# Performance work log

Hardware: AMD Instinct MI355X
Metric: run time of the kernel (lower is better)

## Reference

```python
import jax
import jax.numpy as jnp
from jax import lax

D_MODEL = 2048
BATCH = 2
SEQ = 4096
DEPTH = 2
DEC_BATCH = 4
DEC_SEQ = 2048

GRID_W = 64
PLE_DIM = 256
D_FF = 4 * D_MODEL
ROPE_THETA = 10000.0
EPS = 1e-6

MLA_HEADS = 8
MLA_NOPE = 128
MLA_ROPE = 64
MLA_QK = MLA_NOPE + MLA_ROPE
MLA_V = 128
Q_LORA = 512
KV_LORA = 256
MLA_QBLOCK = 128

NA_HEADS = 8
NA_HEAD_DIM = 128
NA_KH_MAX = 8
NA_KW = 16

SWA_HEADS = 16
SWA_KV_HEADS = 4
SWA_HEAD_DIM = 128
SWA_WINDOW = 128
SWA_BLOCK = 128

EVEN_IN = Q_LORA + KV_LORA + MLA_ROPE + 3 * NA_HEADS * NA_HEAD_DIM
EVEN_MIX = MLA_HEADS * MLA_V + NA_HEADS * NA_HEAD_DIM
ODD_IN = (SWA_HEADS + 2 * SWA_KV_HEADS) * SWA_HEAD_DIM
ODD_MIX = SWA_HEADS * SWA_HEAD_DIM
N_EVEN = (DEPTH + 1) // 2
N_ODD = DEPTH // 2


def rms_norm(x, g):
    xf = x.astype(jnp.float32)
    y = xf * lax.rsqrt(jnp.mean(xf * xf, axis=-1, keepdims=True) + EPS)
    return (y * g.astype(jnp.float32)).astype(x.dtype)


def rope_tables(T, dim):
    inv_freq = 1.0 / (ROPE_THETA ** (jnp.arange(0, dim, 2, dtype=jnp.float32) / dim))
    ang = jnp.arange(T, dtype=jnp.float32)[:, None] * inv_freq[None, :]
    return jnp.cos(ang), jnp.sin(ang)


def apply_rope(x, cos, sin):
    half = x.shape[-1] // 2
    x1, x2 = x[..., :half], x[..., half:]
    c = cos[:, None, :].astype(x.dtype)
    s = sin[:, None, :].astype(x.dtype)
    return jnp.concatenate([x1 * c - x2 * s, x2 * c + x1 * s], axis=-1)


def mla_attention(q_lat, kv_lat, k_rope, q_a_norm, w_q_b, kv_a_norm, w_kv_b,
                  q_nope_norm, q_rope_norm, k_nope_norm, k_rope_norm):
    B, T, _ = q_lat.shape
    q = (rms_norm(q_lat, q_a_norm) @ w_q_b).reshape(B, T, MLA_HEADS, MLA_QK)
    kv = (rms_norm(kv_lat, kv_a_norm) @ w_kv_b).reshape(B, T, MLA_HEADS, MLA_NOPE + MLA_V)
    cos, sin = rope_tables(T, MLA_ROPE)
    q_nope = rms_norm(q[..., :MLA_NOPE], q_nope_norm)
    q_rope = apply_rope(rms_norm(q[..., MLA_NOPE:], q_rope_norm), cos, sin)
    k_nope = rms_norm(kv[..., :MLA_NOPE], k_nope_norm)
    v = kv[..., MLA_NOPE:]
    k_r = apply_rope(rms_norm(k_rope, k_rope_norm)[:, :, None, :], cos, sin)[:, :, 0, :]
    scale = MLA_QK ** -0.5
    nb = T // MLA_QBLOCK
    qn_blocks = q_nope.reshape(B, nb, MLA_QBLOCK, MLA_HEADS, MLA_NOPE).transpose(1, 0, 2, 3, 4)
    qr_blocks = q_rope.reshape(B, nb, MLA_QBLOCK, MLA_HEADS, MLA_ROPE).transpose(1, 0, 2, 3, 4)

    def attend_block(blk):
        qn, qr = blk
        s = jnp.einsum('bqhd,bkhd->bhqk', qn, k_nope) + jnp.einsum('bqhd,bkd->bhqk', qr, k_r)
        p = jax.nn.softmax(s.astype(jnp.float32) * scale, axis=-1).astype(v.dtype)
        return jnp.einsum('bhqk,bkhd->bqhd', p, v)

    o = lax.map(attend_block, (qn_blocks, qr_blocks))
    return o.transpose(1, 0, 2, 3, 4).reshape(B, T, MLA_HEADS * MLA_V)


def neighbourhood_attention(q, k, v, rpb):
    B, T, H, dh = q.shape
    rows = T // GRID_W
    kh = min(NA_KH_MAX, rows)
    col = jnp.arange(GRID_W)
    c_start = jnp.clip(col - NA_KW // 2, 0, GRID_W - NA_KW)
    kcol = c_start[:, None] + jnp.arange(NA_KW)[None, :]
    dc_idx = kcol - col[:, None] + (NA_KW - 1)
    scale = dh ** -0.5
    q_rows = q.reshape(B, rows, GRID_W, H, dh).transpose(1, 0, 2, 3, 4)

    def row_block(args):
        r, q_row = args
        r_start = jnp.clip(r - kh // 2, 0, rows - kh)
        krow = r_start + jnp.arange(kh)
        idx = krow[None, :, None] * GRID_W + kcol[:, None, :]
        kg = k[:, idx]
        vg = v[:, idx]
        dr_idx = krow - r + (NA_KH_MAX - 1)
        bias = rpb[:, dr_idx[None, :, None], dc_idx[:, None, :]]
        s = jnp.einsum('bwhd,bwijhd->bhwij', q_row, kg).astype(jnp.float32) * scale
        s = s + bias[None].astype(jnp.float32)
        p = jax.nn.softmax(s.reshape(B, H, GRID_W, kh * NA_KW), axis=-1)
        p = p.reshape(B, H, GRID_W, kh, NA_KW).astype(v.dtype)
        return jnp.einsum('bhwij,bwijhd->bwhd', p, vg)

    o = lax.map(row_block, (jnp.arange(rows), q_rows))
    return o.transpose(1, 0, 2, 3, 4).reshape(B, T, H * dh)


def sliding_window_attention(q, k, v, sinks):
    B, T, H, dh = q.shape
    hkv = k.shape[2]
    G = H // hkv
    nb = T // SWA_BLOCK
    qb = q.reshape(B, nb, SWA_BLOCK, hkv, G, dh)
    pad = ((0, 0), (SWA_BLOCK, SWA_BLOCK), (0, 0), (0, 0))
    kp = jnp.pad(k, pad).reshape(B, nb + 2, SWA_BLOCK, hkv, dh)
    vp = jnp.pad(v, pad).reshape(B, nb + 2, SWA_BLOCK, hkv, dh)
    kw = jnp.concatenate([kp[:, :-2], kp[:, 1:-1], kp[:, 2:]], axis=2)
    vw = jnp.concatenate([vp[:, :-2], vp[:, 1:-1], vp[:, 2:]], axis=2)
    qpos = jnp.arange(T).reshape(nb, SWA_BLOCK)
    kpos = (jnp.arange(nb)[:, None] - 1) * SWA_BLOCK + jnp.arange(3 * SWA_BLOCK)[None, :]
    mask = ((jnp.abs(qpos[:, :, None] - kpos[:, None, :]) <= SWA_WINDOW)
            & (kpos[:, None, :] >= 0) & (kpos[:, None, :] < T))
    scale = dh ** -0.5
    s = jnp.einsum('bnqkgd,bnskd->bnkgqs', qb, kw).astype(jnp.float32) * scale
    s = jnp.where(mask[None, :, None, None], s, -jnp.inf)
    sink = jnp.broadcast_to(sinks.astype(jnp.float32).reshape(hkv, G)[None, None, :, :, None, None],
                            s.shape[:-1] + (1,))
    p = jax.nn.softmax(jnp.concatenate([s, sink], axis=-1), axis=-1)[..., :-1]
    o = jnp.einsum('bnkgqs,bnskd->bnqkgd', p.astype(v.dtype), vw)
    return o.reshape(B, T, H * dh)


def even_mixer(h, w_in, q_a_norm, w_q_b, kv_a_norm, w_kv_b, q_nope_norm, q_rope_norm,
               k_nope_norm, k_rope_norm, na_q_norm, na_k_norm, na_rpb, w_out):
    B, T, _ = h.shape
    z = h @ w_in
    o1 = Q_LORA
    o2 = o1 + KV_LORA
    o3 = o2 + MLA_ROPE
    na_w = NA_HEADS * NA_HEAD_DIM
    o4 = o3 + na_w
    o5 = o4 + na_w
    mla_out = mla_attention(z[..., :o1], z[..., o1:o2], z[..., o2:o3], q_a_norm, w_q_b,
                            kv_a_norm, w_kv_b, q_nope_norm, q_rope_norm, k_nope_norm, k_rope_norm)
    nq = rms_norm(z[..., o3:o4].reshape(B, T, NA_HEADS, NA_HEAD_DIM), na_q_norm)
    nk = rms_norm(z[..., o4:o5].reshape(B, T, NA_HEADS, NA_HEAD_DIM), na_k_norm)
    nv = z[..., o5:].reshape(B, T, NA_HEADS, NA_HEAD_DIM)
    na_out = neighbourhood_attention(nq, nk, nv, na_rpb)
    return jnp.concatenate([mla_out, na_out], axis=-1) @ w_out


def odd_mixer(h, w_in, q_norm, k_norm, sinks, w_out):
    B, T, _ = h.shape
    z = h @ w_in
    nq = SWA_HEADS * SWA_HEAD_DIM
    nkv = SWA_KV_HEADS * SWA_HEAD_DIM
    q = rms_norm(z[..., :nq].reshape(B, T, SWA_HEADS, SWA_HEAD_DIM), q_norm)
    k = rms_norm(z[..., nq:nq + nkv].reshape(B, T, SWA_KV_HEADS, SWA_HEAD_DIM), k_norm)
    v = z[..., nq + nkv:].reshape(B, T, SWA_KV_HEADS, SWA_HEAD_DIM)
    cos, sin = rope_tables(T, SWA_HEAD_DIM)
    q = apply_rope(q, cos, sin)
    k = apply_rope(k, cos, sin)
    return sliding_window_attention(q, k, v, sinks) @ w_out


def squared_relu_mlp(h, w_up, w_down):
    a = jax.nn.relu(h @ w_up)
    return (a * a) @ w_down


def per_layer_embedding(x, p_i, w_gate, w_proj, g):
    return jax.nn.sigmoid(x @ w_gate) * rms_norm(p_i @ w_proj, g)


def setup_inputs(seed: int = 0) -> dict:
    key = jax.random.key(seed)
    ks = list(jax.random.split(key, 40))

    def nrm(shape, scale):
        return jax.random.normal(ks.pop(), shape, jnp.float32) * scale

    def gain(shape):
        return 1.0 + 0.1 * jax.random.normal(ks.pop(), shape, jnp.float32)

    D = D_MODEL
    return {
        'x_prompt': nrm((BATCH, SEQ, D), 1.0),
        'x_sample': nrm((DEC_BATCH, DEC_SEQ, D), 1.0),
        'p_prompt': nrm((DEPTH, BATCH, SEQ, PLE_DIM), 1.0),
        'p_sample': nrm((DEPTH, DEC_BATCH, DEC_SEQ, PLE_DIM), 1.0),
        'attn_norm': gain((DEPTH, D)),
        'mlp_norm': gain((DEPTH, D)),
        'w_up': nrm((DEPTH, D, D_FF), D ** -0.5),
        'w_down': nrm((DEPTH, D_FF, D), D_FF ** -0.5),
        'ple_gate': nrm((DEPTH, D, D), D ** -0.5),
        'ple_proj': nrm((DEPTH, PLE_DIM, D), PLE_DIM ** -0.5),
        'ple_norm': gain((DEPTH, D)),
        'ev_w_in': nrm((N_EVEN, D, EVEN_IN), D ** -0.5),
        'mla_q_a_norm': gain((N_EVEN, Q_LORA)),
        'mla_w_q_b': nrm((N_EVEN, Q_LORA, MLA_HEADS * MLA_QK), Q_LORA ** -0.5),
        'mla_kv_a_norm': gain((N_EVEN, KV_LORA)),
        'mla_w_kv_b': nrm((N_EVEN, KV_LORA, MLA_HEADS * (MLA_NOPE + MLA_V)), KV_LORA ** -0.5),
        'mla_q_nope_norm': gain((N_EVEN, MLA_NOPE)),
        'mla_q_rope_norm': gain((N_EVEN, MLA_ROPE)),
        'mla_k_nope_norm': gain((N_EVEN, MLA_NOPE)),
        'mla_k_rope_norm': gain((N_EVEN, MLA_ROPE)),
        'na_q_norm': gain((N_EVEN, NA_HEAD_DIM)),
        'na_k_norm': gain((N_EVEN, NA_HEAD_DIM)),
        'na_rpb': nrm((N_EVEN, NA_HEADS, 2 * NA_KH_MAX - 1, 2 * NA_KW - 1), 0.5),
        'ev_w_out': nrm((N_EVEN, EVEN_MIX, D), EVEN_MIX ** -0.5),
        'od_w_in': nrm((N_ODD, D, ODD_IN), D ** -0.5),
        'swa_q_norm': gain((N_ODD, SWA_HEAD_DIM)),
        'swa_k_norm': gain((N_ODD, SWA_HEAD_DIM)),
        'swa_sinks': nrm((N_ODD, SWA_HEADS), 1.0),
        'od_w_out': nrm((N_ODD, ODD_MIX, D), ODD_MIX ** -0.5),
    }


def reference(x_prompt, x_sample, p_prompt, p_sample, attn_norm, mlp_norm, w_up, w_down,
              ple_gate, ple_proj, ple_norm, ev_w_in, mla_q_a_norm, mla_w_q_b, mla_kv_a_norm,
              mla_w_kv_b, mla_q_nope_norm, mla_q_rope_norm, mla_k_nope_norm, mla_k_rope_norm,
              na_q_norm, na_k_norm, na_rpb, ev_w_out, od_w_in, swa_q_norm, swa_k_norm,
              swa_sinks, od_w_out):
    def run(x, p):
        for i in range(DEPTH):
            j = i // 2
            h = rms_norm(x, attn_norm[i])
            if i % 2 == 0:
                mix = even_mixer(h, ev_w_in[j], mla_q_a_norm[j], mla_w_q_b[j], mla_kv_a_norm[j],
                                 mla_w_kv_b[j], mla_q_nope_norm[j], mla_q_rope_norm[j],
                                 mla_k_nope_norm[j], mla_k_rope_norm[j], na_q_norm[j],
                                 na_k_norm[j], na_rpb[j], ev_w_out[j])
            else:
                mix = odd_mixer(h, od_w_in[j], swa_q_norm[j], swa_k_norm[j], swa_sinks[j],
                                od_w_out[j])
            x = x + mix
            x = x + squared_relu_mlp(rms_norm(x, mlp_norm[i]), w_up[i], w_down[i])
            x = x + per_layer_embedding(x, p[i], ple_gate[i], ple_proj[i], ple_norm[i])
        return x

    y_prompt = run(x_prompt, p_prompt)
    y_sample = run(x_sample, p_sample)
    return (y_prompt, y_sample)
```

## Files before the change

kernel.hip:

```cpp
#include <hip/hip_runtime.h>
#include <hip/hip_cooperative_groups.h>
#include <cstdio>
namespace cg = cooperative_groups;

#define LAS __attribute__((address_space(3)))
typedef unsigned short bf16_t;
typedef short bf16x8 __attribute__((ext_vector_type(8)));
typedef float f32x4 __attribute__((ext_vector_type(4)));
typedef float f32x16 __attribute__((ext_vector_type(16)));
typedef unsigned u32x4 __attribute__((ext_vector_type(4)));
typedef unsigned u32x2 __attribute__((ext_vector_type(2)));

constexpr int M = 16384, D = 2048, DFF = 8192;
constexpr int EV_IN = 3904, EV_INP = 4096, OD_IN = 3072;
constexpr float EPS = 1e-6f;
constexpr float LOG2E = 1.4426950408889634f;
constexpr int NTHREADS = 512, NWAVES = 8;
constexpr int LDS_BYTES = 136 * 1024;
#ifndef ONLY
#define ONLY 0xffffffff
#endif
#define PH(b) (((ONLY) >> (b)) & 1u)
#ifndef REP_CONV
#define REP_CONV 1
// ... 417 lines not shown
}

__device__ __forceinline__ void transpose_item(const float* W, int K, int N, bf16_t* WT, LAS float* scr, int item, int lane, const float* gk) {
    const int nblk = N / 64, kb = item / nblk, nb = item % nblk, k0 = 64 * kb, n0 = 64 * nb;
    f32x4 v[16];
#pragma unroll
    for (int i = 0; i < 16; ++i) { const int kk = 4 * i + (lane >> 4); v[i] = *(const f32x4*)(W + (size_t)(k0 + kk) * N + n0 + 4 * (lane & 15)); }
    if (gk) {
#pragma unroll
        for (int i = 0; i < 16; ++i) v[i] *= gk[k0 + 4 * i + (lane >> 4)]; }
#pragma unroll
    for (int i = 0; i < 16; ++i) { LAS float* d = scr + (4 * i + (lane >> 4)) * 65 + 4 * (lane & 15); d[0] = v[i][0]; d[1] = v[i][1]; d[2] = v[i][2]; d[3] = v[i][3]; }
    asm volatile("s_waitcnt lgkmcnt(0)" ::: "memory");
    const int c = lane & 7;
#pragma unroll
    for (int j = 0; j < 8; ++j) { const int n = (lane >> 3) + 8 * j; const LAS float* s = scr + (8 * c) * 65 + n;
        u32x4 o; o.x = cvt_pk_bf16(s[0 * 65], s[1 * 65]); o.y = cvt_pk_bf16(s[2 * 65], s[3 * 65]); o.z = cvt_pk_bf16(s[4 * 65], s[5 * 65]); o.w = cvt_pk_bf16(s[6 * 65], s[7 * 65]);
        *(u32x4*)(WT + (size_t)(n0 + n) * K + k0 + 8 * c) = o; }
    asm volatile("s_waitcnt lgkmcnt(0)" ::: "memory");
}
__device__ __forceinline__ void convert_matrix(const float* W, int K, int N, bf16_t* WT, LAS float* scr, int gw, int ngw, int lane, const float* gk = nullptr) {
    const int nitems = (K / 64) * (N / 64);
    for (int it = gw; it < nitems; it += ngw) transpose_item(W, K, N, WT, scr, it, lane, gk);
}

__device__ __forceinline__ void norm_row(const float* xrow, const float* g, bf16_t* orow, float* xcopy, int lane) {
    f32x4 v[8]; float s = 0.f;
#pragma unroll
    for (int j = 0; j < 4; ++j) { v[2 * j] = ((const f32x4*)xrow)[2 * (lane + 64 * j)]; v[2 * j + 1] = ((const f32x4*)xrow)[2 * (lane + 64 * j) + 1]; }
#pragma unroll
    for (int j = 0; j < 8; ++j) s += (v[j][0] * v[j][0] + v[j][1] * v[j][1]) + (v[j][2] * v[j][2] + v[j][3] * v[j][3]);
    if (xcopy) {
#pragma unroll
        for (int j = 0; j < 4; ++j) { ((f32x4*)xcopy)[2 * (lane + 64 * j)] = v[2 * j]; ((f32x4*)xcopy)[2 * (lane + 64 * j) + 1] = v[2 * j + 1]; } }
    const float rinv = 1.0f / sqrtf(wave_sum(s) * (1.f / D) + EPS);
#pragma unroll
    for (int j = 0; j < 4; ++j) { const f32x4 g0 = ((const f32x4*)g)[2 * (lane + 64 * j)], g1 = ((const f32x4*)g)[2 * (lane + 64 * j) + 1]; const f32x4 a = v[2 * j], c = v[2 * j + 1];
        u32x4 w; w.x = cvt_pk_bf16(a[0] * rinv * g0[0], a[1] * rinv * g0[1]); w.y = cvt_pk_bf16(a[2] * rinv * g0[2], a[3] * rinv * g0[3]);
        w.z = cvt_pk_bf16(c[0] * rinv * g1[0], c[1] * rinv * g1[1]); w.w = cvt_pk_bf16(c[2] * rinv * g1[2], c[3] * rinv * g1[3]);
        ((u32x4*)orow)[lane + 64 * j] = w; }
}
__device__ __forceinline__ float rinv_row_bf16(const bf16_t* erow, int lane) {
    float s = 0.f;
#pragma unroll
    for (int j = 0; j < 4; ++j) { const u32x4 w = ((const u32x4*)erow)[lane + 64 * j];
        const float a0 = bflo(w.x), a1 = bfhi(w.x), a2 = bflo(w.y), a3 = bfhi(w.y), a4 = bflo(w.z), a5 = bfhi(w.z), a6 = bflo(w.w), a7 = bfhi(w.w);
        s += (a0 * a0 + a1 * a1) + (a2 * a2 + a3 * a3) + (a4 * a4 + a5 * a5) + (a6 * a6 + a7 * a7); }
    return 1.0f / sqrtf(wave_sum(s) * (1.f / D) + EPS);
}
__device__ __forceinline__ void conv_p_row(const float* prow, bf16_t* orow, int lane) {
    const f32x4 v = ((const f32x4*)prow)[lane]; u32x2 w; w.x = cvt_pk_bf16(v[0], v[1]); w.y = cvt_pk_bf16(v[2], v[3]); ((u32x2*)orow)[lane] = w;
}

__device__ __forceinline__ void vt_item(LAS unsigned char* lds, const bf16_t* src, int sstride, bf16_t* vt_rows, int tok0) {
    int tid = threadIdx.x; asm volatile("" : "+v"(tid));
    constexpr int TROW = 272;
#pragma unroll
    for (int i = 0; i < 2; ++i) { const int cid = tid + i * 512, row = cid >> 4, cc = cid & 15;
        const u32x4 v = *(const u32x4*)(src + (size_t)row * sstride + cc * 8);
        *(LAS u32x4*)(lds + row * TROW + cc * 16) = v; }
    __syncthreads();
#pragma unroll
    for (int i = 0; i < 2; ++i) { const int wid2 = tid + i * 512, d = wid2 >> 3, ck = wid2 & 7;
        unsigned short e[8];
#pragma unroll
        for (int j = 0; j < 8; ++j) { const int quad = (ck & 1) * 2 + (j >> 2); const int q2 = (quad == 1) ? 2 : (quad == 2 ? 1 : quad); const int t = (ck >> 1) * 16 + q2 * 4 + (j & 3);
            e[j] = *(const LAS unsigned short*)(lds + t * TROW + d * 2); }
        u32x4 o; o.x = e[0] | ((unsigned)e[1] << 16); o.y = e[2] | ((unsigned)e[3] << 16); o.z = e[4] | ((unsigned)e[5] << 16); o.w = e[6] | ((unsigned)e[7] << 16);
        *(u32x4*)(vt_rows + (size_t)d * M + tok0 + ck * 8) = o; }
    __syncthreads();
}

__device__ __forceinline__ int crow(int r, int hi) { return (r & 3) + 8 * (r >> 2) + 4 * hi; }
template <int DQK> struct AG { static constexpr int KROW = DQK * 2 + 16, KBUF = 64 * KROW, VROW = 144, VBUF = 128 * VROW, VOFF = 2 * KBUF, KC = (64 * DQK / 8) / 512, RPB_OFF = 2 * KBUF + 3 * VBUF; };

template <int DQK, int MODE>
__device__ __forceinline__ void attn_unit(LAS unsigned char* lds, const bf16_t* qptr, const bf16_t* kbase, int kstride, const bf16_t* vtbase,
                                          int tile_lo, int tile_hi, int wlo, int whi, int a0  , int a1  ,
                                          float m_init, float l_init, bf16_t* optr) {
    typedef AG<DQK> G;
    int tid = threadIdx.x; asm volatile("" : "+v"(tid));
    const int lane = tid & 63, r32 = lane & 31, hh = lane >> 5;
    bf16x8 qf[DQK / 16];
#pragma unroll
    for (int dc = 0; dc < DQK / 16; ++dc) qf[dc] = *(const bf16x8*)(qptr + dc * 16 + hh * 8);
    f32x16 O[4];
#pragma unroll
    for (int i = 0; i < 4; ++i)
#pragma unroll
        for (int j = 0; j < 16; ++j) O[i][j] = 0.f;
    float m = m_init, l = l_init;
    const int nt = tile_hi - tile_lo;
    u32x4 kreg[G::KC], vreg[2];
    int krow_[G::KC], kcc_[G::KC];
#pragma unroll
    for (int i = 0; i < G::KC; ++i) { const int cid = tid + i * 512; krow_[i] = cid / (DQK / 8); kcc_[i] = cid % (DQK / 8); }
#define ATT_LOAD(tile) do { const size_t key0 = (size_t)(tile) * 64; \
        _Pragma("unroll") for (int i = 0; i < G::KC; ++i) kreg[i] = *(const u32x4*)(kbase + (key0 + krow_[i]) * kstride + kcc_[i] * 8); \
        _Pragma("unroll") for (int i = 0; i < 2; ++i) { const int cid = tid + i * 512; vreg[i] = *(const u32x4*)(vtbase + (size_t)(cid >> 3) * M + key0 + (cid & 7) * 8); } } while (0)
#define ATT_WRITE(kslot, vslot) do { LAS unsigned char* kb_ = lds + (kslot) * G::KBUF; LAS unsigned char* vb_ = lds + G::VOFF + (vslot) * G::VBUF; \
        _Pragma("unroll") for (int i = 0; i < G::KC; ++i) *(LAS u32x4*)(kb_ + krow_[i] * G::KROW + kcc_[i] * 16) = kreg[i]; \
        _Pragma("unroll") for (int i = 0; i < 2; ++i) { const int cid = tid + i * 512; *(LAS u32x4*)(vb_ + (cid >> 3) * G::VROW + (cid & 7) * 16) = vreg[i]; } } while (0)
#define ATT_PV(vslot) do { const LAS unsigned char* vb = lds + G::VOFF + (vslot) * G::VBUF; \
        _Pragma("unroll") for (int db = 0; db < 4; ++db) _Pragma("unroll") for (int ks = 0; ks < 4; ++ks) { \
            const bf16x8 va = *(const LAS bf16x8*)(vb + (db * 32 + r32) * G::VROW + ks * 32 + hh * 16); \
            O[db] = __builtin_amdgcn_mfma_f32_32x32x16_bf16(va, pf[ks], O[db], 0, 0, 0); } } while (0)
// ... 71 lines not shown
            l += ps;
            { u32x4 w;
              w.x = cvt_pk_bf16(S0[0], S0[1]); w.y = cvt_pk_bf16(S0[2], S0[3]); w.z = cvt_pk_bf16(S0[4], S0[5]); w.w = cvt_pk_bf16(S0[6], S0[7]); pf[0] = *(bf16x8*)&w;
              w.x = cvt_pk_bf16(S0[8], S0[9]); w.y = cvt_pk_bf16(S0[10], S0[11]); w.z = cvt_pk_bf16(S0[12], S0[13]); w.w = cvt_pk_bf16(S0[14], S0[15]); pf[1] = *(bf16x8*)&w;
              w.x = cvt_pk_bf16(S1[0], S1[1]); w.y = cvt_pk_bf16(S1[2], S1[3]); w.z = cvt_pk_bf16(S1[4], S1[5]); w.w = cvt_pk_bf16(S1[6], S1[7]); pf[2] = *(bf16x8*)&w;
              w.x = cvt_pk_bf16(S1[8], S1[9]); w.y = cvt_pk_bf16(S1[10], S1[11]); w.z = cvt_pk_bf16(S1[12], S1[13]); w.w = cvt_pk_bf16(S1[14], S1[15]); pf[3] = *(bf16x8*)&w; }
            if (!late) ATT_PV(vcur); else { have_pf = true; vprev = vcur; }
        }
        if (it + 1 < nt) ATT_WRITE(buf ^ 1, vnext);
        vcur = vnext;
        __syncthreads();
    }
    if (late && have_pf) ATT_PV(vprev);
#undef ATT_LOAD
#undef ATT_WRITE
#undef ATT_PV
    { auto rr = __builtin_amdgcn_permlane32_swap(__float_as_uint(l), __float_as_uint(l), false, false); l = __uint_as_float(rr[0]) + __uint_as_float(rr[1]); }
    const float inv = 1.0f / l;
#pragma unroll
    for (int db = 0; db < 4; ++db)
#pragma unroll
        for (int t = 0; t < 2; ++t) {
            const unsigned x0 = cvt_pk_bf16(O[db][8 * t + 0] * inv, O[db][8 * t + 1] * inv), x1 = cvt_pk_bf16(O[db][8 * t + 2] * inv, O[db][8 * t + 3] * inv);
            const unsigned y0 = cvt_pk_bf16(O[db][8 * t + 4] * inv, O[db][8 * t + 5] * inv), y1 = cvt_pk_bf16(O[db][8 * t + 6] * inv, O[db][8 * t + 7] * inv);
            auto r0 = __builtin_amdgcn_permlane32_swap(x0, y0, false, false); auto r1 = __builtin_amdgcn_permlane32_swap(x1, y1, false, false);
            u32x4 w = {r0[0], r1[0], r0[1], r1[1]};
            *(u32x4*)(optr + db * 32 + 16 * t + 8 * hh) = w;
        }
    __syncthreads();
}

__global__ void __launch_bounds__(NTHREADS, 2) fwd_megakernel(Params P) {
    extern __shared__ __attribute__((aligned(16))) unsigned char lds_raw[];
    LAS unsigned char* lds = (LAS unsigned char*)lds_raw;
    cg::grid_group grid = cg::this_grid();
    if (threadIdx.x < 4) ((LAS unsigned*)(lds + LDS_BYTES - 16))[threadIdx.x] = 0u;
    __syncthreads();
    XcdBarrier xbar;
    { KARG(kpb); xbar = xcd_barrier_post((unsigned*)(kpb->ws + WS_BAR), (volatile LAS unsigned*)(lds + LDS_BYTES - 16)); }
#define GRID_SYNC() xcd_barrier(xbar)
    { KARG(kpc); if (kpc->ws == nullptr) grid.sync(); }
#define PHASE_VARS \
    KARG(kp); unsigned char* ws = kp->ws; float* X = kp->out; \
    int tid = threadIdx.x; asm volatile("" : "+v"(tid)); const int lane = tid & 63, wave = __builtin_amdgcn_readfirstlane(tid >> 6); \
    int bid = blockIdx.x; asm volatile("" : "+s"(bid)); const int G = gridDim.x; const int gw = bid * NWAVES + wave, ngw = G * NWAVES; \
    bf16_t* H = (bf16_t*)(ws + WS_H); bf16_t* E = (bf16_t*)(ws + WS_E); bf16_t* PB = (bf16_t*)(ws + WS_PB); \
    float* SS = (float*)(ws + WS_SS); float* ROPE64 = (float*)(ws + WS_ROPE64); float* ROPE128 = (float*)(ws + WS_ROPE128); \
    LAS float* scr = (LAS float*)(lds + wave * 16640); \
    (void)X; (void)H; (void)E; (void)PB; (void)SS; (void)ROPE64; (void)ROPE128; (void)scr; (void)gw; (void)ngw; (void)lane; (void)G

    if (PH(0)) {
        PHASE_VARS;
        _Pragma("unroll 1") for (int rep_ = 0; rep_ < REP_CONV; ++rep_) {
        convert_matrix(kp->in[I_PLE_PROJ], 256, D, (bf16_t*)(ws + W_PROJ), scr, gw, ngw, lane);
        convert_matrix(kp->in[I_EV_WIN], D, EV_IN, (bf16_t*)(ws + W_EVIN), scr, gw, ngw, lane);
        convert_matrix(kp->in[I_WQB], 512, 1536, (bf16_t*)(ws + W_QB), scr, gw, ngw, lane);
        convert_matrix(kp->in[I_WKVB], 256, 2048, (bf16_t*)(ws + W_KVB), scr, gw, ngw, lane);
        convert_matrix(kp->in[I_EV_WOUT], D, D, (bf16_t*)(ws + W_EVOUT), scr, gw, ngw, lane);
        }
        for (int i = bid * NTHREADS + tid; i < 4096 * 32; i += G * NTHREADS) { const int pos = i >> 5, f = i & 31;
            const float inv = exp2f(-(float)(2 * f) / 64.0f * 13.287712379549449f);
            double rev = (double)pos * (double)inv * 0.15915494309189535; rev -= floor(rev);
            ROPE64[i] = __builtin_amdgcn_cosf((float)rev); ROPE64[4096 * 32 + i] = __builtin_amdgcn_sinf((float)rev); }
        for (int i = bid * NTHREADS + tid; i < 4096 * 64; i += G * NTHREADS) { const int pos = i >> 6, f = i & 63;
            const float inv = exp2f(-(float)(2 * f) / 128.0f * 13.287712379549449f);
            double rev = (double)pos * (double)inv * 0.15915494309189535; rev -= floor(rev);
            ROPE128[i] = __builtin_amdgcn_cosf((float)rev); ROPE128[4096 * 64 + i] = __builtin_amdgcn_sinf((float)rev); }
        _Pragma("unroll 1") for (int rp_ = 0; rp_ < REP_PREP; ++rp_) for (int row = gw; row < M; row += ngw) {
            const float* xr = row < 8192 ? kp->in[I_XP] + (size_t)row * D : kp->in[I_XS] + (size_t)(row - 8192) * D;
            norm_row(xr, kp->in[I_ATTN_NORM], H + (size_t)row * D, nullptr, lane);
            const float* pr = row < 8192 ? kp->in[I_PP] + (size_t)row * 256 : kp->in[I_PS] + (size_t)(row - 8192) * 256;
            conv_p_row(pr, PB + (size_t)row * 256, lane);
            conv_p_row(pr + (size_t)8192 * 256, (bf16_t*)(ws + WS_PB1) + (size_t)row * 256, lane);
        }
        for (int i = bid * NTHREADS + tid; i < 5 * M; i += G * NTHREADS) SS[i] = 0.f;
    }
    GRID_SYNC();

    if (PH(1)) { PHASE_VARS; pg8::EpiBf16<0> Ep{(bf16_t*)(ws + B_Z), EV_INP, nullptr, nullptr}; pg8::run_gemm(lds, H, (const bf16_t*)(ws + W_EVIN), EV_INP, D, Ep); }
    GRID_SYNC();

    if (PH(2)) {
        PHASE_VARS;
        const bf16_t* Z = (const bf16_t*)(ws + B_Z);
        bf16_t* QN = (bf16_t*)(ws + B_QN); bf16_t* KVN = (bf16_t*)(ws + B_KVN); bf16_t* KR = (bf16_t*)(ws + B_KR);
        bf16_t* NQ = (bf16_t*)(ws + B_NQ); bf16_t* NK = (bf16_t*)(ws + B_NK); bf16_t* NVT = (bf16_t*)(ws + B_NVT);
        const float CNA = 0.08838834764831845f * LOG2E;
        _Pragma("unroll 1") for (int rp_ = 0; rp_ < REP_PREP; ++rp_) for (int tok = gw; tok < M; tok += ngw) {
            const bf16_t* z = Z + (size_t)tok * EV_INP; const int pos = tok_pos(tok);
            { const u32x4 w = *(const u32x4*)(z + 8 * lane);
              float v[8] = {bflo(w.x), bfhi(w.x), bflo(w.y), bfhi(w.y), bflo(w.z), bfhi(w.z), bflo(w.w), bfhi(w.w)}; float s = 0.f;
#pragma unroll
              for (int j = 0; j < 8; ++j) s += v[j] * v[j];
              const float ri = 1.0f / sqrtf(wave_sum(s) * (1.f / 512.f) + EPS); const float* g = kp->in[I_QA_NORM] + 8 * lane;
              u32x4 o; o.x = cvt_pk_bf16(v[0] * ri * g[0], v[1] * ri * g[1]); o.y = cvt_pk_bf16(v[2] * ri * g[2], v[3] * ri * g[3]); o.z = cvt_pk_bf16(v[4] * ri * g[4], v[5] * ri * g[5]); o.w = cvt_pk_bf16(v[6] * ri * g[6], v[7] * ri * g[7]);
              *(u32x4*)(QN + (size_t)tok * 512 + 8 * lane) = o; }
            { const u32x2 w = *(const u32x2*)(z + 512 + 4 * lane);
              float v[4] = {bflo(w.x), bfhi(w.x), bflo(w.y), bfhi(w.y)}; const float s = (v[0] * v[0] + v[1] * v[1]) + (v[2] * v[2] + v[3] * v[3]);
              const float ri = 1.0f / sqrtf(wave_sum(s) * (1.f / 256.f) + EPS); const float* g = kp->in[I_KVA_NORM] + 4 * lane;
              u32x2 o; o.x = cvt_pk_bf16(v[0] * ri * g[0], v[1] * ri * g[1]); o.y = cvt_pk_bf16(v[2] * ri * g[2], v[3] * ri * g[3]);
              *(u32x2*)(KVN + (size_t)tok * 256 + 4 * lane) = o; }
            { const float v = bf2f(z[768 + lane]); const float ri = 1.0f / sqrtf(wave_sum(v * v) * (1.f / 64.f) + EPS);
              const float y = v * ri * kp->in[I_KROPE_NORM][lane]; const float yp = __shfl_xor(y, 32);
              const float c = ROPE64[pos * 32 + (lane & 31)], s = ROPE64[4096 * 32 + pos * 32 + (lane & 31)];
              const float o = lane < 32 ? y * c - yp * s : y * c + yp * s;
              KR[(size_t)tok * 64 + lane] = f2bf(o); }
#pragma unroll
            for (int p = 0; p < 2; ++p) {
                const int d0 = 8 * (lane & 15);
                { const u32x4 w = *(const u32x4*)(z + 832 + p * 512 + 8 * lane);
                  float v[8] = {bflo(w.x), bfhi(w.x), bflo(w.y), bfhi(w.y), bflo(w.z), bfhi(w.z), bflo(w.w), bfhi(w.w)}; float s = 0.f;
#pragma unroll
                  for (int j = 0; j < 8; ++j) s += v[j] * v[j];
                  const float ri = CNA / sqrtf(group_sum<16>(s) * (1.f / 128.f) + EPS); const float* g = kp->in[I_NAQ_NORM] + d0;
                  u32x4 o; o.x = cvt_pk_bf16(v[0] * ri * g[0], v[1] * ri * g[1]); o.y = cvt_pk_bf16(v[2] * ri * g[2], v[3] * ri * g[3]); o.z = cvt_pk_bf16(v[4] * ri * g[4], v[5] * ri * g[5]); o.w = cvt_pk_bf16(v[6] * ri * g[6], v[7] * ri * g[7]);
                  *(u32x4*)(NQ + (size_t)tok * 1024 + p * 512 + 8 * lane) = o; }
                { const u32x4 w = *(const u32x4*)(z + 1856 + p * 512 + 8 * lane);
                  float v[8] = {bflo(w.x), bfhi(w.x), bflo(w.y), bfhi(w.y), bflo(w.z), bfhi(w.z), bflo(w.w), bfhi(w.w)}; float s = 0.f;
#pragma unroll
                  for (int j = 0; j < 8; ++j) s += v[j] * v[j];
                  const float ri = 1.0f / sqrtf(group_sum<16>(s) * (1.f / 128.f) + EPS); const float* g = kp->in[I_NAK_NORM] + d0;
                  u32x4 o; o.x = cvt_pk_bf16(v[0] * ri * g[0], v[1] * ri * g[1]); o.y = cvt_pk_bf16(v[2] * ri * g[2], v[3] * ri * g[3]); o.z = cvt_pk_bf16(v[4] * ri * g[4], v[5] * ri * g[5]); o.w = cvt_pk_bf16(v[6] * ri * g[6], v[7] * ri * g[7]);
                  *(u32x4*)(NK + (size_t)tok * 1024 + p * 512 + 8 * lane) = o; }
            }
        }
        __syncthreads();
// ... 18 lines not shown
#pragma unroll
        for (int j = 0; j < 8; ++j) gqr[j] = kp->in[I_QROPE_NORM][sl * 8 + j];
        _Pragma("unroll 1") for (int rp_ = 0; rp_ < REP_PREP; ++rp_) for (int tok = gw; tok < M; tok += ngw) {
            const int pos = tok_pos(tok);
            const bf16_t* q = Q1 + (size_t)tok * 1536 + hq * 192; bf16_t* qo = QM + (size_t)tok * 1536 + hq * 192;
            const bf16_t* k = KV1 + (size_t)tok * 2048 + hq * 256; bf16_t* ko = KM + (size_t)tok * 1536 + hq * 192;
            const u32x4 qa = *(const u32x4*)(q + sl * 16), qb = *(const u32x4*)(q + sl * 16 + 8), qr = *(const u32x4*)(q + 128 + sl * 8);
            const u32x4 ka = *(const u32x4*)(k + sl * 16), kb = *(const u32x4*)(k + sl * 16 + 8), krv = *(const u32x4*)(KR + (size_t)tok * 64 + sl * 8);
            const f32x4 c0 = *(const f32x4*)(ROPE64 + pos * 32 + (sl & 3) * 8), c1 = *(const f32x4*)(ROPE64 + pos * 32 + (sl & 3) * 8 + 4);
            const f32x4 s0 = *(const f32x4*)(ROPE64 + 4096 * 32 + pos * 32 + (sl & 3) * 8), s1 = *(const f32x4*)(ROPE64 + 4096 * 32 + pos * 32 + (sl & 3) * 8 + 4);
            { float v[16] = {bflo(qa.x), bfhi(qa.x), bflo(qa.y), bfhi(qa.y), bflo(qa.z), bfhi(qa.z), bflo(qa.w), bfhi(qa.w), bflo(qb.x), bfhi(qb.x), bflo(qb.y), bfhi(qb.y), bflo(qb.z), bfhi(qb.z), bflo(qb.w), bfhi(qb.w)};
              float ss = 0.f;
#pragma unroll
              for (int j = 0; j < 16; ++j) ss += v[j] * v[j];
              const float ri = CM / sqrtf(group_sum<8>(ss) * (1.f / 128.f) + EPS);
              u32x4 o0, o1;
              o0.x = cvt_pk_bf16(v[0] * ri * gqn[0], v[1] * ri * gqn[1]); o0.y = cvt_pk_bf16(v[2] * ri * gqn[2], v[3] * ri * gqn[3]); o0.z = cvt_pk_bf16(v[4] * ri * gqn[4], v[5] * ri * gqn[5]); o0.w = cvt_pk_bf16(v[6] * ri * gqn[6], v[7] * ri * gqn[7]);
              o1.x = cvt_pk_bf16(v[8] * ri * gqn[8], v[9] * ri * gqn[9]); o1.y = cvt_pk_bf16(v[10] * ri * gqn[10], v[11] * ri * gqn[11]); o1.z = cvt_pk_bf16(v[12] * ri * gqn[12], v[13] * ri * gqn[13]); o1.w = cvt_pk_bf16(v[14] * ri * gqn[14], v[15] * ri * gqn[15]);
              *(u32x4*)(qo + sl * 16) = o0; *(u32x4*)(qo + sl * 16 + 8) = o1; }
            { float v[8] = {bflo(qr.x), bfhi(qr.x), bflo(qr.y), bfhi(qr.y), bflo(qr.z), bfhi(qr.z), bflo(qr.w), bfhi(qr.w)};
              const float cc[8] = {c0[0], c0[1], c0[2], c0[3], c1[0], c1[1], c1[2], c1[3]}, sn[8] = {s0[0], s0[1], s0[2], s0[3], s1[0], s1[1], s1[2], s1[3]};
              float ss = 0.f;
#pragma unroll
              for (int j = 0; j < 8; ++j) ss += v[j] * v[j];
              const float ri = 1.0f / sqrtf(group_sum<8>(ss) * (1.f / 64.f) + EPS);
              float o[8];
#pragma unroll
              for (int j = 0; j < 8; ++j) { const float y = v[j] * ri * gqr[j]; const float yp = __shfl_xor(y, 4); o[j] = (sl < 4 ? y * cc[j] - yp * sn[j] : y * cc[j] + yp * sn[j]) * CM; }
              u32x4 w; w.x = cvt_pk_bf16(o[0], o[1]); w.y = cvt_pk_bf16(o[2], o[3]); w.z = cvt_pk_bf16(o[4], o[5]); w.w = cvt_pk_bf16(o[6], o[7]);
              *(u32x4*)(qo + 128 + sl * 8) = w; }
            { float v[16] = {bflo(ka.x), bfhi(ka.x), bflo(ka.y), bfhi(ka.y), bflo(ka.z), bfhi(ka.z), bflo(ka.w), bfhi(ka.w), bflo(kb.x), bfhi(kb.x), bflo(kb.y), bfhi(kb.y), bflo(kb.z), bfhi(kb.z), bflo(kb.w), bfhi(kb.w)};
              float ss = 0.f;
#pragma unroll
              for (int j = 0; j < 16; ++j) ss += v[j] * v[j];
              const float ri = 1.0f / sqrtf(group_sum<8>(ss) * (1.f / 128.f) + EPS);
              u32x4 o0, o1;
              o0.x = cvt_pk_bf16(v[0] * ri * gkn[0], v[1] * ri * gkn[1]); o0.y = cvt_pk_bf16(v[2] * ri * gkn[2], v[3] * ri * gkn[3]); o0.z = cvt_pk_bf16(v[4] * ri * gkn[4], v[5] * ri * gkn[5]); o0.w = cvt_pk_bf16(v[6] * ri * gkn[6], v[7] * ri * gkn[7]);
              o1.x = cvt_pk_bf16(v[8] * ri * gkn[8], v[9] * ri * gkn[9]); o1.y = cvt_pk_bf16(v[10] * ri * gkn[10], v[11] * ri * gkn[11]); o1.z = cvt_pk_bf16(v[12] * ri * gkn[12], v[13] * ri * gkn[13]); o1.w = cvt_pk_bf16(v[14] * ri * gkn[14], v[15] * ri * gkn[15]);
              *(u32x4*)(ko + sl * 16) = o0; *(u32x4*)(ko + sl * 16 + 8) = o1; }
            *(u32x4*)(ko + 128 + sl * 8) = krv;
        }
        __syncthreads();
        _Pragma("unroll 1") for (int rp_ = 0; rp_ < REP_PREP; ++rp_) for (int it = bid; it < 256 * 8; it += G) { const int tt = it >> 3, h = it & 7;
            vt_item(lds, KV1 + (size_t)(tt * 64) * 2048 + h * 256 + 128, 2048, VTM + (size_t)(h * 128) * M, tt * 64); }
    }
    GRID_SYNC();

    if (PH(5)) {
        PHASE_VARS;
        const bf16_t* QM = (const bf16_t*)(ws + HE_QM); const bf16_t* KM = (const bf16_t*)(ws + HE_KM); const bf16_t* VTM = (const bf16_t*)(ws + HE_VTM);
        const bf16_t* NQ = (const bf16_t*)(ws + B_NQ); const bf16_t* NK = (const bf16_t*)(ws + B_NK); const bf16_t* NVT = (const bf16_t*)(ws + B_NVT);
        bf16_t* OC = (bf16_t*)(ws + B_OCAT0);
        const int cslot = (G == 256) ? ((bid >> 3) % 5) : 0; int aunit = 0;
#define A1_CONV() do { if (aunit == cslot) { __syncthreads(); \
            convert_matrix(kp->in[I_WUP], D, DFF, (bf16_t*)(ws + W_UP), scr, gw, ngw, lane, kp->in[I_MLP_NORM]); \
            convert_matrix(kp->in[I_WDOWN], DFF, D, (bf16_t*)(ws + W_DOWN), scr, gw, ngw, lane); \
            convert_matrix(kp->in[I_PLE_GATE], D, D, (bf16_t*)(ws + W_GATE), scr, gw, ngw, lane); \
            __syncthreads(); } ++aunit; } while (0)
        _Pragma("unroll 1") for (int rep_ = 0; rep_ < REP_MLA; ++rep_)
        for (int u = bid; u < 512; u += G) {
            A1_CONV();
            int seqbase, T, h, qb;
            int uu = u; if (G == 256) { const int b = u & 255, x = b & 7, j = b >> 3; uu = (u < 256) ? (x * 2 + (j >> 4)) * 16 + (j & 15) : 256 + (x * 4 + (j >> 3)) * 8 + (j & 7); }
            if (uu < 256) { const int s = uu >> 7; seqbase = s * 4096; T = 4096; h = (uu >> 4) & 7; qb = uu & 15; }
            else { const int v = uu - 256; const int s = v >> 6; seqbase = 8192 + s * 2048; T = 2048; h = (v >> 3) & 7; qb = v & 7; }
            const int tq = seqbase + qb * 256 + wave * 32 + (lane & 31);
            const int t0 = seqbase >> 6, t1 = (seqbase + T) >> 6;
            attn_unit<192, 0>(lds, QM + (size_t)tq * 1536 + h * 192, KM + h * 192, 1536, VTM + (size_t)(h * 128) * M, t0, t1, t0, t1, 0, 0, -1e30f, 0.f, OC + (size_t)tq * 2048 + h * 128);
        }
        _Pragma("unroll 1") for (int rep_ = 0; rep_ < REP_NA; ++rep_)
        for (int u = bid; u < 512; u += G) {
            A1_CONV();
            int seqbase, rows, h, rg;
            int uu = u; if (G == 256) { const int b = u & 255, x = b & 7, j = b >> 3; uu = (u < 256) ? (x * 2 + (j >> 4)) * 16 + (j & 15) : 256 + (x * 4 + (j >> 3)) * 8 + (j & 7); }
            if (uu < 256) { const int s = uu >> 7; seqbase = s * 4096; rows = 64; h = (uu >> 4) & 7; rg = uu & 15; }
            else { const int v = uu - 256; const int s = v >> 6; seqbase = 8192 + s * 2048; rows = 32; h = (v >> 3) & 7; rg = v & 7; }
            { LAS float* rpbL = (LAS float*)(lds + AG<128>::RPB_OFF); for (int i = tid; i < 465; i += NTHREADS) rpbL[i] = kp->in[I_RPB][h * 465 + i] * LOG2E; }
            const int r = rg * 4 + (wave >> 1), c = (wave & 1) * 32 + (lane & 31);
            const int tq = seqbase + r * 64 + c;
            const int st0 = seqbase >> 6;
            int rs_lo = rg * 4 - 4; rs_lo = rs_lo < 0 ? 0 : (rs_lo > rows - 8 ? rows - 8 : rs_lo);
            int rs_hi = rg * 4 + 3 - 4; rs_hi = rs_hi < 0 ? 0 : (rs_hi > rows - 8 ? rows - 8 : rs_hi);
            int rs = r - 4; rs = rs < 0 ? 0 : (rs > rows - 8 ? rows - 8 : rs);
            attn_unit<128, 1>(lds, NQ + (size_t)tq * 1024 + h * 128, NK + h * 128, 1024, NVT + (size_t)(h * 128) * M, st0 + rs_lo, st0 + rs_hi + 8, st0 + rs, st0 + rs + 8, c, 7 - r - st0, -1e30f, 0.f,
                              OC + (size_t)tq * 2048 + 1024 + h * 128);
        }
        if (aunit <= cslot) { aunit = cslot; A1_CONV(); }
#undef A1_CONV
    }
    GRID_SYNC();

    if (PH(6)) { PHASE_VARS; pg8::EpiResidB Ep{nullptr, kp->in[I_XP], kp->in[I_XS], H, SS + 0 * M, nullptr}; pg8::run_gemm(lds, (const bf16_t*)(ws + B_OCAT0), (const bf16_t*)(ws + W_EVOUT), D, D, Ep); }
    if (PH(6)) { PHASE_VARS; pg8::EpiBf16<0> Ep{E, D, nullptr, SS + 3 * M}; pg8::run_gemm(lds, PB, (const bf16_t*)(ws + W_PROJ), D, 256, Ep); }
    GRID_SYNC();

    if (PH(9)) { PHASE_VARS; pg8::EpiBf16<1> Ep{(bf16_t*)(ws + B_ACT), DFF, nullptr, nullptr};
        const int ksp = (G == 256) ? ((bid >> 3) & 7) : (1 << 20);
        pg8::run_gemm(lds, H, (const bf16_t*)(ws + W_UP), DFF, D, Ep, 0, ksp);
        convert_matrix(kp->in[I_OD_WIN], D, OD_IN, (bf16_t*)(ws + W_ODIN), scr, gw, ngw, lane, kp->in[I_ATTN_NORM] + D);
        __syncthreads();
        pg8::run_gemm(lds, H, (const bf16_t*)(ws + W_UP), DFF, D, Ep, ksp, 1 << 20); }
    GRID_SYNC();
    if (PH(10)) { PHASE_VARS; pg8::EpiResidB Ep{H, nullptr, nullptr, (bf16_t*)X, nullptr, SS + 0 * M};
        pg8::run_gemm(lds, (const bf16_t*)(ws + B_ACT), (const bf16_t*)(ws + W_DOWN), D, DFF, Ep); }
    GRID_SYNC();
    if (PH(11)) { PHASE_VARS; pg8::EpiGateB Ep{(const bf16_t*)X, E, SS + 3 * M, kp->in[I_PLE_NORM], H, SS + 2 * M, nullptr};
        pg8::run_gemm(lds, (const bf16_t*)X, (const bf16_t*)(ws + W_GATE), D, D, Ep); }
    GRID_SYNC();

    if (PH(7)) {
            { PHASE_VARS; pg8::EpiBf16<0> Ep{(bf16_t*)(ws + B_Z), OD_IN, SS + 2 * M, nullptr}; pg8::run_gemm(lds, H, (const bf16_t*)(ws + W_ODIN), OD_IN, D, Ep); }
            GRID_SYNC();
            {
                PHASE_VARS;
                const bf16_t* Z3 = (const bf16_t*)(ws + B_Z); bf16_t* SQ = (bf16_t*)(ws + B_SQ); bf16_t* SK = (bf16_t*)(ws + B_SK); bf16_t* SVT = (bf16_t*)(ws + B_SVT);
                const float CS = 0.08838834764831845f * LOG2E;
                const int hs = lane >> 3, j8 = 8 * (lane & 7);
                float gq[16], gk[16];
#pragma unroll
                for (int j = 0; j < 8; ++j) { gq[j] = kp->in[I_SWAQ_NORM][j8 + j]; gq[8 + j] = kp->in[I_SWAQ_NORM][64 + j8 + j]; gk[j] = kp->in[I_SWAK_NORM][j8 + j]; gk[8 + j] = kp->in[I_SWAK_NORM][64 + j8 + j]; }
                _Pragma("unroll 1") for (int rp_ = 0; rp_ < REP_PREP; ++rp_) for (int tok = gw; tok < M; tok += ngw) {
                    const int pos = tok_pos(tok);
                    const f32x4 c0 = *(const f32x4*)(ROPE128 + pos * 64 + j8), c1 = *(const f32x4*)(ROPE128 + pos * 64 + j8 + 4);
                    const f32x4 s0 = *(const f32x4*)(ROPE128 + 4096 * 64 + pos * 64 + j8), s1 = *(const f32x4*)(ROPE128 + 4096 * 64 + pos * 64 + j8 + 4);
                    const float cc[8] = {c0[0], c0[1], c0[2], c0[3], c1[0], c1[1], c1[2], c1[3]}, sn[8] = {s0[0], s0[1], s0[2], s0[3], s1[0], s1[1], s1[2], s1[3]};
                    const bf16_t* z = Z3 + (size_t)tok * OD_IN;
#pragma unroll
                    for (int p = 0; p < 3; ++p) {
                        const int head = 8 * p + hs; const bool act = head < 20; const int hc = act ? head : 19;
                        const bf16_t* src = z + hc * 128;
                        const u32x4 w1 = *(const u32x4*)(src + j8), w2 = *(const u32x4*)(src + 64 + j8);
                        const float a[8] = {bflo(w1.x), bfhi(w1.x), bflo(w1.y), bfhi(w1.y), bflo(w1.z), bfhi(w1.z), bflo(w1.w), bfhi(w1.w)};
                        const float b[8] = {bflo(w2.x), bfhi(w2.x), bflo(w2.y), bfhi(w2.y), bflo(w2.z), bfhi(w2.z), bflo(w2.w), bfhi(w2.w)};
                        float ss = 0.f;
#pragma unroll
                        for (int j = 0; j < 8; ++j) ss += a[j] * a[j] + b[j] * b[j];
                        const bool isq = hc < 16;
                        const float ri = (isq ? CS : 1.0f) / sqrtf(group_sum<8>(ss) * (1.f / 128.f) + EPS);
                        float o1[8], o2[8];
#pragma unroll
                        for (int j = 0; j < 8; ++j) { const float y1 = a[j] * ri * (isq ? gq[j] : gk[j]), y2 = b[j] * ri * (isq ? gq[8 + j] : gk[8 + j]); o1[j] = y1 * cc[j] - y2 * sn[j]; o2[j] = y2 * cc[j] + y1 * sn[j]; }
                        u32x4 v1, v2;
                        v1.x = cvt_pk_bf16(o1[0], o1[1]); v1.y = cvt_pk_bf16(o1[2], o1[3]); v1.z = cvt_pk_bf16(o1[4], o1[5]); v1.w = cvt_pk_bf16(o1[6], o1[7]);
                        v2.x = cvt_pk_bf16(o2[0], o2[1]); v2.y = cvt_pk_bf16(o2[2], o2[3]); v2.z = cvt_pk_bf16(o2[4], o2[5]); v2.w = cvt_pk_bf16(o2[6], o2[7]);
                        bf16_t* dst = isq ? SQ + (size_t)tok * 2048 + hc * 128 : SK + (size_t)tok * 512 + (hc - 16) * 128;
                        if (act) { *(u32x4*)(dst + j8) = v1; *(u32x4*)(dst + 64 + j8) = v2; }
                    }
                }
                __syncthreads();
                _Pragma("unroll 1") for (int rp_ = 0; rp_ < REP_PREP; ++rp_) for (int it = bid; it < 256 * 4; it += G) { const int tt = it >> 2, h = it & 3;
                    vt_item(lds, Z3 + (size_t)(tt * 64) * OD_IN + 2560 + h * 128, OD_IN, SVT + (size_t)(h * 128) * M, tt * 64); }
            }
            GRID_SYNC();
            {
                PHASE_VARS;
                const bf16_t* SQ = (const bf16_t*)(ws + B_SQ); const bf16_t* SK = (const bf16_t*)(ws + B_SK); const bf16_t* SVT = (const bf16_t*)(ws + B_SVT);
                bf16_t* OC = (bf16_t*)(ws + B_OCAT1);
                const int cslot = (G == 256) ? ((bid >> 3) % 5) : 0; int aunit = 0;
#define A2_CONV() do { if (aunit == cslot) { __syncthreads(); \
                    convert_matrix(kp->in[I_OD_WOUT], D, D, (bf16_t*)(ws + W_ODOUT), scr, gw, ngw, lane); \
                    convert_matrix(kp->in[I_WUP] + (size_t)D * DFF, D, DFF, (bf16_t*)(ws + W_UP), scr, gw, ngw, lane, kp->in[I_MLP_NORM] + D); \
                    convert_matrix(kp->in[I_WDOWN] + (size_t)D * DFF, DFF, D, (bf16_t*)(ws + W_DOWN), scr, gw, ngw, lane); \
                    convert_matrix(kp->in[I_PLE_GATE] + (size_t)D * D, D, D, (bf16_t*)(ws + W_GATE1), scr, gw, ngw, lane); \
                    convert_matrix(kp->in[I_PLE_PROJ] + (size_t)256 * D, 256, D, (bf16_t*)(ws + W_PROJ), scr, gw, ngw, lane); \
                    __syncthreads(); } ++aunit; } while (0)
                _Pragma("unroll 1") for (int rep_ = 0; rep_ < REP_SWA; ++rep_)
                for (int u = bid; u < 1024; u += G) {
                    A2_CONV();
                    int kvh = u & 3, ch = u >> 2;
                    if (G == 256) { const int b = u & 255, x = b & 7, j = b >> 3; kvh = u >> 8; ch = 32 * x + j; }
                    const int tok0 = ch * 64;
                    const int seqbase = tok0 < 8192 ? (tok0 & ~4095) : (tok0 & ~2047); const int T = tok0 < 8192 ? 4096 : 2048;
                    const int head = kvh * 4 + (wave >> 1);
                    const int tq = tok0 + (wave & 1) * 32 + (lane & 31);
                    int tlo = ch - 2, thi = ch + 3; const int s0 = seqbase >> 6, s1 = (seqbase + T) >> 6; tlo = tlo < s0 ? s0 : tlo; thi = thi > s1 ? s1 : thi;
                    const float sink = kp->in[I_SINKS][head] * LOG2E;
                    attn_unit<128, 2>(lds, SQ + (size_t)tq * 2048 + head * 128, SK + kvh * 128, 512, SVT + (size_t)(kvh * 128) * M, tlo, thi, tlo, thi, tq, 0, sink, lane < 32 ? 1.f : 0.f,
                                      OC + (size_t)tq * 2048 + head * 128);
                }
                if (aunit <= cslot) { aunit = cslot; A2_CONV(); }
#undef A2_CONV
            }
            GRID_SYNC();
            { PHASE_VARS; pg8::EpiResidB Ep{H, nullptr, nullptr, (bf16_t*)X, SS + 1 * M, nullptr}; pg8::run_gemm(lds, (const bf16_t*)(ws + B_OCAT1), (const bf16_t*)(ws + W_ODOUT), D, D, Ep); }
            { PHASE_VARS; pg8::EpiBf16<0> Ep{E, D, nullptr, SS + 4 * M}; pg8::run_gemm(lds, (const bf16_t*)(ws + WS_PB1), (const bf16_t*)(ws + W_PROJ), D, 256, Ep); }
            GRID_SYNC();
    }
    if (PH(9)) { PHASE_VARS; pg8::EpiBf16<1> Ep{(bf16_t*)(ws + B_ACT), DFF, nullptr, nullptr}; pg8::run_gemm(lds, (const bf16_t*)X, (const bf16_t*)(ws + W_UP), DFF, D, Ep); }
    GRID_SYNC();
    if (PH(10)) { PHASE_VARS; pg8::EpiResidB Ep{(const bf16_t*)X, nullptr, nullptr, H, nullptr, SS + 1 * M}; pg8::run_gemm(lds, (const bf16_t*)(ws + B_ACT), (const bf16_t*)(ws + W_DOWN), D, DFF, Ep); }
    GRID_SYNC();
    if (PH(11)) { PHASE_VARS; pg8::EpiGateF32 Ep{H, E, SS + 4 * M, kp->in[I_PLE_NORM] + D, X}; pg8::run_gemm(lds, H, (const bf16_t*)(ws + W_GATE1), D, D, Ep); }
}

extern "C" void kernel_launch(void* const* d_in, const int* in_sizes, int n_in, void* d_out, int out_size, void* d_ws, size_t ws_size, hipStream_t stream) {
    static int grid_blocks = 0;
    if (!grid_blocks) {
        int dev = 0, cus = 0, per_cu = 0;
        hipGetDevice(&dev);
        hipDeviceGetAttribute(&cus, hipDeviceAttributeMultiprocessorCount, dev);
        hipFuncSetAttribute((const void*)fwd_megakernel, hipFuncAttributeMaxDynamicSharedMemorySize, LDS_BYTES);
        hipOccupancyMaxActiveBlocksPerMultiprocessor(&per_cu, (const void*)fwd_megakernel, NTHREADS, LDS_BYTES);
        if (per_cu < 1) per_cu = 1;
        grid_blocks = cus * per_cu;
        if (ws_size < WS_END) fprintf(stderr, "kernel_launch: workspace too small: %zu < %zu\n", ws_size, (size_t)WS_END);
    }
    Params p{};
    for (int i = 0; i < N_IN; ++i) p.in[i] = (const float*)d_in[i];
    p.out = (float*)d_out; p.ws = (unsigned char*)d_ws;
    (void)hipMemsetAsync((char*)d_ws + WS_BAR, 0, XCD_BAR_WORDS * sizeof(unsigned), stream);
    void* args[] = {&p};
    hipError_t e = hipLaunchCooperativeKernel((const void*)fwd_megakernel, dim3(grid_blocks), dim3(NTHREADS), args, LDS_BYTES, stream);
    if (e != hipSuccess) fprintf(stderr, "cooperative launch failed: %s (grid %d)\n", hipGetErrorString(e), grid_blocks);
}
```

Measured before the change: 3.791 ms.

## Move weight conversions and PLE input casts into attention-phase slots

```diff
diff --git a/kernel.hip b/kernel.hip
--- a/kernel.hip
+++ b/kernel.hip
@@ -493,6 +493,38 @@
     const f32x4 v = ((const f32x4*)prow)[lane]; u32x2 w; w.x = cvt_pk_bf16(v[0], v[1]); w.y = cvt_pk_bf16(v[2], v[3]); ((u32x2*)orow)[lane] = w;
 }
 
+template <int LIST>
+__device__ __forceinline__ void convert_list(KP kp, unsigned char* ws, LAS float* scr, int gw, int ngw, int lane) {
+#pragma unroll 1
+    for (int m = 0; m < (LIST == 0 ? 6 : 5); ++m) {
+        const float* W; int K, N; size_t dst; const float* gk = nullptr;
+        if (LIST == 0) {
+            switch (m) {
+                case 0:  W = kp->in[I_WUP]; K = D; N = DFF; dst = W_UP; gk = kp->in[I_MLP_NORM]; break;
+                case 1:  W = kp->in[I_WDOWN]; K = DFF; N = D; dst = W_DOWN; break;
+                case 2:  W = kp->in[I_PLE_GATE]; K = D; N = D; dst = W_GATE; break;
+                case 3:  W = kp->in[I_EV_WOUT]; K = D; N = D; dst = W_EVOUT; break;
+                case 4:  W = kp->in[I_PLE_PROJ]; K = 256; N = D; dst = W_PROJ; break;
+                default: W = kp->in[I_OD_WIN]; K = D; N = OD_IN; dst = W_ODIN; gk = kp->in[I_ATTN_NORM] + D; break;
+            }
+        } else {
+            switch (m) {
+                case 0:  W = kp->in[I_OD_WOUT]; K = D; N = D; dst = W_ODOUT; break;
+                case 1:  W = kp->in[I_WUP] + (size_t)D * DFF; K = D; N = DFF; dst = W_UP; gk = kp->in[I_MLP_NORM] + D; break;
+                case 2:  W = kp->in[I_WDOWN] + (size_t)D * DFF; K = DFF; N = D; dst = W_DOWN; break;
+                case 3:  W = kp->in[I_PLE_GATE] + (size_t)D * D; K = D; N = D; dst = W_GATE1; break;
+                default: W = kp->in[I_PLE_PROJ] + (size_t)256 * D; K = 256; N = D; dst = W_PROJ; break;
+            }
+        }
+        convert_matrix(W, K, N, (bf16_t*)(ws + dst), scr, gw, ngw, lane, gk);
+    }
+    bf16_t* PBo = (bf16_t*)(ws + (LIST == 0 ? WS_PB : WS_PB1));
+    for (int row = gw; row < M; row += ngw) {
+        const float* pr = (row < 8192 ? kp->in[I_PP] + (size_t)row * 256 : kp->in[I_PS] + (size_t)(row - 8192) * 256) + (LIST == 0 ? (size_t)0 : (size_t)8192 * 256);
+        conv_p_row(pr, PBo + (size_t)row * 256, lane);
+    }
+}
+
 __device__ __forceinline__ void vt_item(LAS unsigned char* lds, const bf16_t* src, int sstride, bf16_t* vt_rows, int tok0) {
     int tid = threadIdx.x; asm volatile("" : "+v"(tid));
     constexpr int TROW = 272;
@@ -670,11 +702,9 @@
     if (PH(0)) {
         PHASE_VARS;
         _Pragma("unroll 1") for (int rep_ = 0; rep_ < REP_CONV; ++rep_) {
-        convert_matrix(kp->in[I_PLE_PROJ], 256, D, (bf16_t*)(ws + W_PROJ), scr, gw, ngw, lane);
         convert_matrix(kp->in[I_EV_WIN], D, EV_IN, (bf16_t*)(ws + W_EVIN), scr, gw, ngw, lane);
         convert_matrix(kp->in[I_WQB], 512, 1536, (bf16_t*)(ws + W_QB), scr, gw, ngw, lane);
         convert_matrix(kp->in[I_WKVB], 256, 2048, (bf16_t*)(ws + W_KVB), scr, gw, ngw, lane);
-        convert_matrix(kp->in[I_EV_WOUT], D, D, (bf16_t*)(ws + W_EVOUT), scr, gw, ngw, lane);
         }
         for (int i = bid * NTHREADS + tid; i < 4096 * 32; i += G * NTHREADS) { const int pos = i >> 5, f = i & 31;
             const float inv = exp2f(-(float)(2 * f) / 64.0f * 13.287712379549449f);
@@ -687,9 +717,6 @@
         _Pragma("unroll 1") for (int rp_ = 0; rp_ < REP_PREP; ++rp_) for (int row = gw; row < M; row += ngw) {
             const float* xr = row < 8192 ? kp->in[I_XP] + (size_t)row * D : kp->in[I_XS] + (size_t)(row - 8192) * D;
             norm_row(xr, kp->in[I_ATTN_NORM], H + (size_t)row * D, nullptr, lane);
-            const float* pr = row < 8192 ? kp->in[I_PP] + (size_t)row * 256 : kp->in[I_PS] + (size_t)(row - 8192) * 256;
-            conv_p_row(pr, PB + (size_t)row * 256, lane);
-            conv_p_row(pr + (size_t)8192 * 256, (bf16_t*)(ws + WS_PB1) + (size_t)row * 256, lane);
         }
         for (int i = bid * NTHREADS + tid; i < 5 * M; i += G * NTHREADS) SS[i] = 0.f;
     }
@@ -814,11 +841,7 @@
         const bf16_t* NQ = (const bf16_t*)(ws + B_NQ); const bf16_t* NK = (const bf16_t*)(ws + B_NK); const bf16_t* NVT = (const bf16_t*)(ws + B_NVT);
         bf16_t* OC = (bf16_t*)(ws + B_OCAT0);
         const int cslot = (G == 256) ? ((bid >> 3) % 5) : 0; int aunit = 0;
-#define A1_CONV() do { if (aunit == cslot) { __syncthreads(); \
-            convert_matrix(kp->in[I_WUP], D, DFF, (bf16_t*)(ws + W_UP), scr, gw, ngw, lane, kp->in[I_MLP_NORM]); \
-            convert_matrix(kp->in[I_WDOWN], DFF, D, (bf16_t*)(ws + W_DOWN), scr, gw, ngw, lane); \
-            convert_matrix(kp->in[I_PLE_GATE], D, D, (bf16_t*)(ws + W_GATE), scr, gw, ngw, lane); \
-            __syncthreads(); } ++aunit; } while (0)
+#define A1_CONV() do { if (aunit == cslot) { __syncthreads(); convert_list<0>(kp, ws, scr, gw, ngw, lane); __syncthreads(); } ++aunit; } while (0)
         _Pragma("unroll 1") for (int rep_ = 0; rep_ < REP_MLA; ++rep_)
         for (int u = bid; u < 512; u += G) {
             A1_CONV();
@@ -857,11 +880,7 @@
     GRID_SYNC();
 
     if (PH(9)) { PHASE_VARS; pg8::EpiBf16<1> Ep{(bf16_t*)(ws + B_ACT), DFF, nullptr, nullptr};
-        const int ksp = (G == 256) ? ((bid >> 3) & 7) : (1 << 20);
-        pg8::run_gemm(lds, H, (const bf16_t*)(ws + W_UP), DFF, D, Ep, 0, ksp);
-        convert_matrix(kp->in[I_OD_WIN], D, OD_IN, (bf16_t*)(ws + W_ODIN), scr, gw, ngw, lane, kp->in[I_ATTN_NORM] + D);
-        __syncthreads();
-        pg8::run_gemm(lds, H, (const bf16_t*)(ws + W_UP), DFF, D, Ep, ksp, 1 << 20); }
+        pg8::run_gemm(lds, H, (const bf16_t*)(ws + W_UP), DFF, D, Ep); }
     GRID_SYNC();
     if (PH(10)) { PHASE_VARS; pg8::EpiResidB Ep{H, nullptr, nullptr, (bf16_t*)X, nullptr, SS + 0 * M};
         pg8::run_gemm(lds, (const bf16_t*)(ws + B_ACT), (const bf16_t*)(ws + W_DOWN), D, DFF, Ep); }
@@ -919,13 +938,7 @@
                 const bf16_t* SQ = (const bf16_t*)(ws + B_SQ); const bf16_t* SK = (const bf16_t*)(ws + B_SK); const bf16_t* SVT = (const bf16_t*)(ws + B_SVT);
                 bf16_t* OC = (bf16_t*)(ws + B_OCAT1);
                 const int cslot = (G == 256) ? ((bid >> 3) % 5) : 0; int aunit = 0;
-#define A2_CONV() do { if (aunit == cslot) { __syncthreads(); \
-                    convert_matrix(kp->in[I_OD_WOUT], D, D, (bf16_t*)(ws + W_ODOUT), scr, gw, ngw, lane); \
-                    convert_matrix(kp->in[I_WUP] + (size_t)D * DFF, D, DFF, (bf16_t*)(ws + W_UP), scr, gw, ngw, lane, kp->in[I_MLP_NORM] + D); \
-                    convert_matrix(kp->in[I_WDOWN] + (size_t)D * DFF, DFF, D, (bf16_t*)(ws + W_DOWN), scr, gw, ngw, lane); \
-                    convert_matrix(kp->in[I_PLE_GATE] + (size_t)D * D, D, D, (bf16_t*)(ws + W_GATE1), scr, gw, ngw, lane); \
-                    convert_matrix(kp->in[I_PLE_PROJ] + (size_t)256 * D, 256, D, (bf16_t*)(ws + W_PROJ), scr, gw, ngw, lane); \
-                    __syncthreads(); } ++aunit; } while (0)
+#define A2_CONV() do { if (aunit == cslot) { __syncthreads(); convert_list<1>(kp, ws, scr, gw, ngw, lane); __syncthreads(); } ++aunit; } while (0)
                 _Pragma("unroll 1") for (int rep_ = 0; rep_ < REP_SWA; ++rep_)
                 for (int u = bid; u < 1024; u += G) {
                     A2_CONV();
```

Measured after the change: 3.784 ms (median of 2 runs). About the same (-0.2%).
